# Kernel optimization log

Measured on AMD Instinct MI355X. Metric: run time of the kernel, lower is better.

The kernel has to match this reference:

```python
import jax, jax.numpy as jnp
from jax import lax
import numpy as np

D_MODEL = 1024
BATCH = 32
SEQ = 256
DEPTH = 2
DEC_BATCH = 4
DEC_SEQ = 1024

GRID_W = 64
CHUNK = 16
N_EVEN = (DEPTH + 1) // 2
N_ODD = DEPTH // 2
EPS = 1e-6
H_A = 4
DK_A = 128
DV_A = 128
H_B = 4
DK_B = 64
DV_B = 128
GLA_RANK = 16
GLA_GATE_NORM = 16.0
H_C = 8
DK_C = 128
DV_C = 128
ROPE_BASE = 10000.0

W_A = H_A * DV_A
W_B = H_B * DV_B
W_EVEN = W_A + W_B
W_ODD = H_C * DV_C
EVEN_SPLITS = [H_A * DK_A, W_A, H_A * DK_A, H_A * DK_A, W_A, H_B * DK_B, H_B * DK_B, W_B, W_B, GLA_RANK, GLA_RANK]
EVEN_SPLIT_IDX = np.cumsum(EVEN_SPLITS)[:-1].tolist()
D_IN_EVEN = int(sum(EVEN_SPLITS))
ODD_SPLIT_IDX = [H_C * DK_C, 2 * H_C * DK_C, 2 * H_C * DK_C + W_ODD]
D_IN_ODD = 2 * H_C * DK_C + 2 * W_ODD


def rms_norm(x, w):
    xf = x.astype(jnp.float32)
    y = xf * lax.rsqrt(jnp.mean(xf * xf, axis=-1, keepdims=True) + EPS)
    return (y * w.astype(jnp.float32)).astype(x.dtype)


def group_rms_norm(o, w):
    b, t, h, v = o.shape
    of = o.astype(jnp.float32)
    y = of * lax.rsqrt(jnp.mean(of * of, axis=-1, keepdims=True) + EPS)
    return y.reshape(b, t, h * v) * w.astype(jnp.float32)


def grid_angles(T):
    rows = T // GRID_W
    t_row = jnp.repeat(jnp.arange(rows), GRID_W).astype(jnp.float32)
    t_col = jnp.tile(jnp.arange(GRID_W), rows).astype(jnp.float32)
    half = DK_C // 2
    inv = ROPE_BASE ** (-jnp.arange(0, half, 2, dtype=jnp.float32) / half)
    ang_r = t_row[:, None] * inv
    ang_c = t_col[:, None] * inv
    ang = jnp.concatenate([ang_r, ang_r, ang_c, ang_c], axis=-1)
    return jnp.cos(ang), jnp.sin(ang)


def apply_grid_rope(x, cos, sin):
    half = DK_C // 2
    qd = half // 2
    def rot(a):
        return jnp.concatenate([-a[..., qd:], a[..., :qd]], axis=-1)
    xr = jnp.concatenate([rot(x[..., :half]), rot(x[..., half:])], axis=-1)
    return x * cos[None, :, None, :] + xr * sin[None, :, None, :]


def chunk_gated_linear(q, k, v, log_g, s0):
    f32 = jnp.float32
    q, k, v, log_g, s0 = (a.astype(f32) for a in (q, k, v, log_g, s0))
    b_, t, h, kd = q.shape
    n = t // CHUNK
    rs = lambda a: a.reshape(b_, n, CHUNK, h, a.shape[-1])
    qc, kc, vc, gc = rs(q), rs(k), rs(v), rs(log_g)
    bcum = jnp.cumsum(gc, axis=2)
    b_last = bcum[:, :, -1]
    causal = jnp.tril(jnp.ones((CHUNK, CHUNK), dtype=bool))
    diff = bcum[:, :, :, None] - bcum[:, :, None, :]
    decay = jnp.exp(jnp.where(causal[None, None, :, :, None, None], diff, -jnp.inf))
    if log_g.shape[-1] == 1:
        scores = jnp.einsum('bnthk,bnshk->bntsh', qc, kc) * decay[..., 0]
    else:
        scores = jnp.einsum('bnthk,bnshk,bntshk->bntsh', qc, kc, decay)
    o_intra = jnp.einsum('bntsh,bnshv->bnthv', scores, vc)
    q_dec = qc * jnp.exp(bcum)
    k_dec = kc * jnp.exp(b_last[:, :, None] - bcum)
    chunk_kv = jnp.einsum('bnshk,bnshv->bnhkv', k_dec, vc)
    g_chunk = jnp.exp(b_last)

    def step(S, inp):
        g_n, kv_n = inp
        return g_n[..., None] * S + kv_n, S

    s_final, s_prev = lax.scan(step, s0, (jnp.moveaxis(g_chunk, 1, 0), jnp.moveaxis(chunk_kv, 1, 0)))
    s_prev = jnp.moveaxis(s_prev, 0, 1)
    o_inter = jnp.einsum('bnthk,bnhkv->bnthv', q_dec, s_prev)
    o = (o_intra + o_inter).reshape(b_, t, h, v.shape[-1])
    return o, s_final


def bidir_scan(q, k_pair, v, lg_pair, s0):
    flip = lambda a: a[:, ::-1]
    o_f, s_f = chunk_gated_linear(q, k_pair[0], v, lg_pair[0], s0[:, 0])
    o_b, s_b = chunk_gated_linear(flip(q), flip(k_pair[1]), flip(v), flip(lg_pair[1]), s0[:, 1])
    return o_f + flip(o_b), jnp.stack([s_f, s_b], axis=1)


def even_mixer(h, s0_a, s0_b, lb, w_in, gk_w, gk_b, gn_w, w_out):
    b_, t, _ = h.shape
    p = h @ w_in
    aq, ai, af_f, af_b, ag, bq, bk, bv, bg, bl_f, bl_b = jnp.split(p, EVEN_SPLIT_IDX, axis=-1)
    hd = lambda a, nh: a.reshape(b_, t, nh, -1)
    lbf = lb.astype(jnp.float32)
    def log_forget(a):
        return jnp.logaddexp(jnp.log(lbf), jnp.log1p(-lbf) + jax.nn.log_sigmoid(a.astype(jnp.float32)))
    lf_f = hd(log_forget(af_f), H_A)
    lf_b = hd(log_forget(af_b), H_A)
    o_a, st_a = bidir_scan(hd(jax.nn.silu(aq), H_A), (-jnp.expm1(lf_f), -jnp.expm1(lf_b)),
                           hd(ai, H_A), (lf_f, lf_b), s0_a)
    def gla_log_gate(low, d):
        return jax.nn.log_sigmoid((low @ gk_w[d] + gk_b[d]).astype(jnp.float32)) / GLA_GATE_NORM
    kb = hd(bk, H_B)
    o_b, st_b = bidir_scan(hd(bq, H_B) * (DK_B ** -0.5), (kb, kb), hd(bv, H_B),
                           (hd(gla_log_gate(bl_f, 0), H_B), hd(gla_log_gate(bl_b, 1), H_B)), s0_b)
    o = jnp.concatenate([o_a, o_b], axis=2)
    o = group_rms_norm(o, gn_w).astype(h.dtype) * jax.nn.silu(jnp.concatenate([ag, bg], axis=-1))
    return o @ w_out, st_a, st_b


def odd_mixer(h, s0, decay_logit, w_in, gn_w, w_out, rope):
    b_, t, _ = h.shape
    p = h @ w_in
    q, k, v, g = jnp.split(p, ODD_SPLIT_IDX, axis=-1)
    q = q.reshape(b_, t, H_C, DK_C)
    k = k.reshape(b_, t, H_C, DK_C) * (DK_C ** -0.5)
    if rope is not None:
        q = apply_grid_rope(q, rope[0], rope[1])
        k = apply_grid_rope(k, rope[0], rope[1])
    lg = jax.nn.log_sigmoid(decay_logit.astype(jnp.float32))
    lg_f = jnp.broadcast_to(lg[0][:, None], (b_, t, H_C, 1))
    lg_b = jnp.broadcast_to(lg[1][:, None], (b_, t, H_C, 1))
    o, st = bidir_scan(q, (k, k), v.reshape(b_, t, H_C, DV_C), (lg_f, lg_b), s0)
    o = group_rms_norm(o, gn_w).astype(h.dtype) * jax.nn.silu(g)
    return o @ w_out, st


def setup_inputs(seed: int = 0) -> dict:
    key = jax.random.key(seed)
    ks = jax.random.split(key, 24)
    f32 = jnp.float32
    nrm = lambda k, shape, s: jax.random.normal(k, shape, f32) * s
    ret_init = jnp.asarray(np.log(2.0 ** (5.0 + np.arange(H_C)) - 1.0), dtype=f32)
    return {
        "x_prompt": nrm(ks[0], (BATCH, SEQ, D_MODEL), 1.0),
        "x_sample": nrm(ks[1], (DEC_BATCH, DEC_SEQ, D_MODEL), 1.0),
        "state_hgrn": nrm(ks[2], (DEC_BATCH, N_EVEN, 2, H_A, DK_A, DV_A), 0.5),
        "state_gla": nrm(ks[3], (DEC_BATCH, N_EVEN, 2, H_B, DK_B, DV_B), 0.5),
        "state_ret": nrm(ks[4], (DEC_BATCH, N_ODD, 2, H_C, DK_C, DV_C), 1.0),
        "c": nrm(ks[5], (DEC_BATCH, D_MODEL), 1.0),
        "c_ctx": nrm(ks[6], (D_MODEL,), 1.0),
        "norm_w": 1.0 + nrm(ks[7], (DEPTH, D_MODEL), 0.02),
        "ada_w": nrm(ks[8], (DEPTH, D_MODEL, 3 * D_MODEL), 0.5 * D_MODEL ** -0.5),
        "ada_b": nrm(ks[9], (DEPTH, 3 * D_MODEL), 0.02),
        "w_in_even": nrm(ks[10], (N_EVEN, D_MODEL, D_IN_EVEN), D_MODEL ** -0.5),
        "hgrn_lb": nrm(ks[11], (N_EVEN + 1, H_A * DK_A), 0.5),
        "gla_gk_w": nrm(ks[12], (N_EVEN, 2, GLA_RANK, H_B * DK_B), GLA_RANK ** -0.5),
        "gla_gk_b": nrm(ks[13], (N_EVEN, 2, H_B * DK_B), 0.02),
        "gn_even": 1.0 + nrm(ks[14], (N_EVEN, W_EVEN), 0.02),
        "w_out_even": nrm(ks[15], (N_EVEN, W_EVEN, D_MODEL), W_EVEN ** -0.5),
        "w_in_odd": nrm(ks[16], (N_ODD, D_MODEL, D_IN_ODD), D_MODEL ** -0.5),
        "ret_decay": ret_init[None, None, :] + nrm(ks[17], (N_ODD, 2, H_C), 0.1),
        "gn_odd": 1.0 + nrm(ks[18], (N_ODD, W_ODD), 0.02),
        "w_out_odd": nrm(ks[19], (N_ODD, W_ODD, D_MODEL), W_ODD ** -0.5),
        "final_norm_w": 1.0 + nrm(ks[20], (D_MODEL,), 0.02),
    }


def reference(x_prompt, x_sample, state_hgrn, state_gla, state_ret, c, c_ctx, norm_w, ada_w, ada_b,
              w_in_even, hgrn_lb, gla_gk_w, gla_gk_b, gn_even, w_out_even, w_in_odd, ret_decay, gn_odd,
              w_out_odd, final_norm_w):
    f32 = jnp.float32
    b_ctx = x_prompt.shape[0]
    lbs = jnp.cumsum(jax.nn.softmax(hgrn_lb.astype(f32), axis=0), axis=0)
    cond_ctx = jax.nn.silu(c_ctx)[None, None, :]
    cond_lat = jax.nn.silu(c)[:, None, :]
    rope = grid_angles(x_sample.shape[1])
    x_c, x_l = x_prompt, x_sample
    new_hgrn, new_gla, new_ret = [], [], []
    for l in range(DEPTH):
        i = l // 2
        sh_c, sc_c, g_c = jnp.split(cond_ctx @ ada_w[l] + ada_b[l], 3, axis=-1)
        sh_l, sc_l, g_l = jnp.split(cond_lat @ ada_w[l] + ada_b[l], 3, axis=-1)
        h_c = rms_norm(x_c, norm_w[l]) * (1.0 + sc_c) + sh_c
        h_l = rms_norm(x_l, norm_w[l]) * (1.0 + sc_l) + sh_l
        if l % 2 == 0:
            z_a = jnp.zeros((b_ctx, 2, H_A, DK_A, DV_A), f32)
            z_b = jnp.zeros((b_ctx, 2, H_B, DK_B, DV_B), f32)
            out_c, st_a, st_b = even_mixer(h_c, z_a, z_b, lbs[i], w_in_even[i], gla_gk_w[i], gla_gk_b[i],
                                           gn_even[i], w_out_even[i])
            out_l, _, _ = even_mixer(h_l, state_hgrn[:, i], state_gla[:, i], lbs[i], w_in_even[i],
                                     gla_gk_w[i], gla_gk_b[i], gn_even[i], w_out_even[i])
            new_hgrn.append(st_a)
            new_gla.append(st_b)
        else:
            z_c = jnp.zeros((b_ctx, 2, H_C, DK_C, DV_C), f32)
            out_c, st_c = odd_mixer(h_c, z_c, ret_decay[i], w_in_odd[i], gn_odd[i], w_out_odd[i], None)
            out_l, _ = odd_mixer(h_l, state_ret[:, i], ret_decay[i], w_in_odd[i], gn_odd[i], w_out_odd[i], rope)
            new_ret.append(st_c)
        x_c = x_c + g_c * out_c
        x_l = x_l + g_l * out_l
    y_prompt = rms_norm(x_c, final_norm_w)
    y_sample = rms_norm(x_l, final_norm_w)
    new_state_hgrn = jnp.stack(new_hgrn, axis=1)
    new_state_gla = jnp.stack(new_gla, axis=1)
    new_state_ret = jnp.stack(new_ret, axis=1)
    return (y_prompt, y_sample, new_state_hgrn, new_state_gla, new_state_ret)
```

## Files before the change

kernel.hip:

```cpp
#include <hip/hip_runtime.h>
#include <hip/hip_cooperative_groups.h>
#include <cstdio>
namespace cg = cooperative_groups;

#define DI __device__ __forceinline__
#define LAS __attribute__((address_space(3)))
typedef unsigned short bf16_t;
typedef short bf16x8 __attribute__((ext_vector_type(8)));
typedef short s16x4 __attribute__((ext_vector_type(4)));
typedef float f32x4 __attribute__((ext_vector_type(4)));
typedef unsigned u32x4 __attribute__((ext_vector_type(4)));
typedef unsigned u32x2 __attribute__((ext_vector_type(2)));
typedef _Float16 f16x8 __attribute__((ext_vector_type(8)));

constexpr int TCTX = 8192, TALL = 12288;
constexpr size_t OFF_BTIN0 = 0, OFF_BTOUT0 = 8454144, OFF_BTIN1 = 10551296, OFF_BTOUT1 = 18939904, OFF_MODP = 21037056,
                 OFF_MOD = 22020096, OFF_ROPE = 22142976, OFF_A = 22159360, OFF_P = 47325184, OFF_GG = OFF_P + 75497472,
                 OFF_LG = 147988480, OFF_OF = 198320128, OFF_OB = 223485952, OFF_D0 = OFF_LG + 25165824, OFF_BAR = 248651776, WS_NEED = 248651776 + 16384;
constexpr size_t OUT_HGRN = 12582912, OUT_GLA = 16777216, OUT_RET = 18874368;

struct Params {
  const float *x_prompt, *x_sample, *state_hgrn, *state_gla, *state_ret, *c, *c_ctx, *norm_w, *ada_w, *ada_b, *w_in_even, *hgrn_lb,
      *gla_gk_w, *gla_gk_b, *gn_even, *w_out_even, *w_in_odd, *ret_decay, *gn_odd, *w_out_odd, *final_norm_w;
  float* out;
  unsigned char* ws;
};

typedef float f32x2 __attribute__((ext_vector_type(2)));
typedef __bf16 bf16v2 __attribute__((ext_vector_type(2)));
DI unsigned cvt_pk_bf16(float lo, float hi) { const f32x2 v = {lo, hi}; const bf16v2 b = __builtin_convertvector(v, bf16v2); return __builtin_bit_cast(unsigned, b); }
DI int opaque_i(int x) { asm volatile("" : "+v"(x)); return x; }
DI float bf_lo(unsigned u) { return __uint_as_float(u << 16); }
DI float bf_hi(unsigned u) { return __uint_as_float(u & 0xffff0000u); }
DI float silu_f(float x) { return x * __builtin_amdgcn_rcpf(1.0f + __expf(-x)); }
DI float logsigmoid_f(float x) { return fminf(x, 0.f) - __logf(1.0f + __expf(-fabsf(x))); }
DI void unpack8(const u32x4& u, float* f) {
  f[0] = bf_lo(u.x); f[1] = bf_hi(u.x); f[2] = bf_lo(u.y); f[3] = bf_hi(u.y); f[4] = bf_lo(u.z); f[5] = bf_hi(u.z); f[6] = bf_lo(u.w); f[7] = bf_hi(u.w);
}
DI u32x4 pack8(const float* f) { u32x4 w; w.x = cvt_pk_bf16(f[0], f[1]); w.y = cvt_pk_bf16(f[2], f[3]); w.z = cvt_pk_bf16(f[4], f[5]); w.w = cvt_pk_bf16(f[6], f[7]); return w; }
DI float wave_sum(float v) {
#pragma unroll
  for (int o = 32; o >= 1; o >>= 1) v += __shfl_xor(v, o);
  return v;
}

#define XB_TMO      128
#define XB_XCNT(j)  (256  + 64 * (j))
#define XB_XSUB(j)  (1280 + 64 * (j))
#define XB_XGEN(j)  (2304 + 64 * (j))
#define XB_TOP      3328
#define XB_TOPGEN   3392
#define XCD_BAR_WORDS 3456
#define XB_SPIN_CAP (1u << 18)
DI unsigned xb_ld(unsigned* p) { return __hip_atomic_load(p, __ATOMIC_RELAXED, __HIP_MEMORY_SCOPE_AGENT); }
DI unsigned xb_add(unsigned* p, unsigned v) { return __hip_atomic_fetch_add(p, v, __ATOMIC_RELAXED, __HIP_MEMORY_SCOPE_AGENT); }
DI unsigned xb_xcc_id() { return (unsigned)__builtin_amdgcn_s_getreg((3 << 11) | 20) & 0xFu; }
#define XB_SPIN(cond, bar) do { unsigned _sp = 0; while (cond) { __builtin_amdgcn_s_sleep(1); \
    if ((++_sp & 255u) == 0u) { if (xb_ld(&(bar)[XB_TMO])) break; if (_sp > XB_SPIN_CAP) { atomicAdd(&(bar)[XB_TMO], 1u); break; } } } } while (0)
struct XcdBarrier { unsigned* bar; unsigned x; volatile LAS unsigned* st; };
DI XcdBarrier xcd_barrier_post(unsigned* bar, volatile LAS unsigned* st) {
  XcdBarrier b; b.bar = bar; b.x = xb_xcc_id(); b.st = st;
  if (threadIdx.x == 0) (void)xb_add(&bar[XB_XCNT(b.x)], 1u);
  return b;
}
DI void xcd_barrier_complete(unsigned* bar, unsigned x, unsigned& nloc, unsigned& nx) {
  const unsigned G = gridDim.x * gridDim.y * gridDim.z;
  unsigned sum, cnt, mine, sp = 0u;
  for (;;) {
    sum = 0u; cnt = 0u; mine = 0u;
#pragma unroll
    for (unsigned j = 0; j < 16; ++j) { const unsigned c = xb_ld(&bar[XB_XCNT(j)]); sum += c; cnt += (c > 0u) ? 1u : 0u; mine = (j == x) ? c : mine; }
    if (sum == G) break;
    __builtin_amdgcn_s_sleep(1);
    if ((++sp & 255u) == 0u) { if (xb_ld(&bar[XB_TMO])) break; if (sp > XB_SPIN_CAP) { atomicAdd(&bar[XB_TMO], 1u); break; } }
  }
  nloc = mine > 0u ? mine : 1u; nx = cnt > 0u ? cnt : 1u;
}
DI void xcd_barrier(const XcdBarrier& b) {
  asm volatile("s_waitcnt vmcnt(0)" ::: "memory");
  __syncthreads();
  if (threadIdx.x == 0) {
    unsigned* bar = b.bar;
    __builtin_amdgcn_s_waitcnt(0);
    unsigned nloc = b.st[0], nx = b.st[1];
    if (nloc == 0u) { xcd_barrier_complete(bar, b.x, nloc, nx); b.st[0] = nloc; b.st[1] = nx; }
    const unsigned old = xb_add(&bar[XB_XSUB(b.x)], 1u);
    const unsigned gen = old / nloc;
    if (old + 1u == (gen + 1u) * nloc) {
      __builtin_amdgcn_fence(__ATOMIC_RELEASE, "agent");
      asm volatile("s_waitcnt vmcnt(0)" ::: "memory");
      const unsigned og = xb_add(&bar[XB_TOP], 1u);
      const unsigned tg = og / nx;
      if (og + 1u == (tg + 1u) * nx) xb_add(&bar[XB_TOPGEN], 1u);
      else XB_SPIN(xb_ld(&bar[XB_TOPGEN]) == tg, bar);
      __builtin_amdgcn_fence(__ATOMIC_ACQUIRE, "agent");
      xb_add(&bar[XB_XGEN(b.x)], 1u);
      asm volatile("s_waitcnt vmcnt(0)" ::: "memory");
    } else {
      XB_SPIN(xb_ld(&bar[XB_XGEN(b.x)]) == gen, bar);
      __builtin_amdgcn_fence(__ATOMIC_ACQUIRE, "agent");
      asm volatile("s_waitcnt vmcnt(0)" ::: "memory");
    }
  }
  __syncthreads();
}

namespace pg8 {
constexpr int BM = 256, BK = 64, HALF = 128, HTB = HALF * BK * 2, STAGE_BYTES = 8 * HTB, NXCD = 8, WGM = 8;
DI int lds_byte(int r, int c) { const int st = (r >> 4) * 2 + (c >> 5), rr = r & 15, cc = c & 31, ob = rr * 64 + cc * 2; return st * 1024 + (ob ^ (((ob >> 9) & 1) << 5)); }
DI void stage_rc(int b, int& R, int& C) { const int st = b / 1024, sb = b % 1024, swz = sb ^ (((sb >> 9) & 1) << 5); R = (st >> 1) * 16 + swz / 64; C = (st & 1) * 32 + (swz % 64) / 2; }
DI int perm32(int rho) { const int n = rho >> 4, i = rho & 15; return 8 * (i >> 2) + 4 * n + (i & 3); }
struct Unit { int pm, pn; };
struct Gemm { const bf16_t* A; const bf16_t* Bt; int M, N, K; };
struct StaticOrder {
  int nM, nN, nwg, G, c;
  DI void init(int M, int N, int G_, int c_) { nM = M / BM; nN = N / BM; nwg = nM * nN; G = G_; c = c_; }
  DI bool next(int i, Unit& u) const {
    const long L = (long)i * G + c; if (L >= nwg) return false;
    int wgid = (int)L; { const int q = nwg / NXCD, r = nwg % NXCD, xcd = wgid % NXCD, off = wgid / NXCD; wgid = (xcd < r ? xcd * (q + 1) : r * (q + 1) + (xcd - r) * q) + off; }
    const int nig = WGM * nN, gid = wgid / nig, fm = gid * WGM, gsz = (nM - fm) < WGM ? (nM - fm) : WGM;
    u.pm = fm + ((wgid % nig) % gsz); u.pn = (wgid % nig) / gsz; return true;
  }
};

template <class Epi>
DI void gemm_phase(LAS unsigned char* lds, const Gemm g, const StaticOrder& S, const Epi& E) {
  const int tid = opaque_i((int)threadIdx.x), wid = __builtin_amdgcn_readfirstlane(tid >> 6), lane = tid & 63, wr = wid >> 2, wc = wid & 3, fr = lane & 15, fq = lane >> 4;
  const int K = g.K, nt = K / BK;
  unsigned voffA[2], voffB[2];
#pragma unroll
  for (int i = 0; i < 2; ++i) { int R, C; stage_rc(tid * 16 + i * 8192, R, C); const int Rb = Epi::PERM ? ((R & ~31) + perm32(R & 31)) : R;
    voffA[i] = (unsigned)(R * K + C) * 2u; voffB[i] = (unsigned)(Rb * K + C) * 2u; }
  const size_t kstep = (size_t)(BK * 2);
  const size_t hstep = (size_t)HALF * K * 2;
  const size_t tstep = 2 * hstep;
  const unsigned ldsw = (unsigned)wid * 1024u;
  const int aoff = lds_byte(wr * 64 + fr, fq * 8), boff = lds_byte(wc * 32 + fr, fq * 8);
#define PG8_SA(b, h) (((b) * 2 + (h)) * HTB)
#define PG8_SB(b, h) ((4 + (b) * 2 + (h)) * HTB)
#define PG8_STAGE(bufoff, gbase, voff) do { _Pragma("unroll") for (int _i = 0; _i < 2; ++_i) \
        __builtin_amdgcn_global_load_lds((const unsigned*)((const char*)(gbase) + (voff)[_i]), (LAS unsigned*)(lds + (bufoff) + ldsw + _i * 8192), 16, 0, 0); } while (0)
#define PG8_LDA(dst, b, h) do { _Pragma("unroll") for (int m = 0; m < 4; ++m) _Pragma("unroll") for (int k = 0; k < 2; ++k) dst[m][k] = *(const LAS bf16x8*)(lds + PG8_SA(b, h) + aoff + m * 2048 + k * 1024); } while (0)
#define PG8_LDB(dst, b, h) do { _Pragma("unroll") for (int n = 0; n < 2; ++n) _Pragma("unroll") for (int k = 0; k < 2; ++k) dst[n][k] = *(const LAS bf16x8*)(lds + PG8_SB(b, h) + boff + n * 2048 + k * 1024); } while (0)
#define PG8_MMA(ai, bj, At, Bt) do { __builtin_amdgcn_s_setprio(1); _Pragma("unroll") for (int m = 0; m < 4; ++m) _Pragma("unroll") for (int n = 0; n < 2; ++n) _Pragma("unroll") for (int k = 0; k < 2; ++k) \
        acc[ai][bj][m][n] = __builtin_amdgcn_mfma_f32_16x16x32_bf16(Bt[n][k], At[m][k], acc[ai][bj][m][n], 0, 0, 0); __builtin_amdgcn_s_setprio(0); } while (0)
#define PG8_WAIT_V(n) asm volatile("s_waitcnt vmcnt(" #n ")" ::: "memory")
#define PG8_WAIT_L(n) asm volatile("s_waitcnt lgkmcnt(" #n ")" ::: "memory")
#define PG8_BAR __builtin_amdgcn_s_barrier()
#define PG8_SCHED __builtin_amdgcn_sched_barrier(0)
  Unit cur, nxt; int ui = 0;
  if (!S.next(0, cur)) return;
  f32x4 acc[2][2][4][2];
#pragma unroll
  for (int a = 0; a < 2; ++a)
#pragma unroll
    for (int b = 0; b < 2; ++b)
#pragma unroll
      for (int m = 0; m < 4; ++m)
#pragma unroll
        for (int n = 0; n < 2; ++n) acc[a][b][m][n] = (f32x4){0.f, 0.f, 0.f, 0.f};
  bf16x8 At[4][2], B0[2][2], B1[2][2];
  const char* cA = (const char*)g.A + (size_t)cur.pm * tstep; const char* cB = (const char*)g.Bt + (size_t)cur.pn * tstep;
  PG8_STAGE(PG8_SB(0, 0), cB, voffB); PG8_STAGE(PG8_SA(0, 0), cA, voffA); PG8_STAGE(PG8_SB(0, 1), cB + hstep, voffB); PG8_STAGE(PG8_SA(0, 1), cA + hstep, voffA);
  if (wr == 1) PG8_BAR;
  PG8_WAIT_V(4); PG8_BAR;
  PG8_STAGE(PG8_SB(1, 0), cB + kstep, voffB); PG8_STAGE(PG8_SA(1, 0), cA + kstep, voffA); PG8_STAGE(PG8_SB(1, 1), cB + hstep + kstep, voffB);
  PG8_WAIT_V(6); PG8_BAR;
  for (;;) {
    const bool has_next = S.next(ui + 1, nxt);
    const char* nA = has_next ? (const char*)g.A + (size_t)nxt.pm * tstep : cA; const char* nB = has_next ? (const char*)g.Bt + (size_t)nxt.pn * tstep : cB;
    for (int t = 0; t < nt; t += 2) {
// ... 490 lines not shown
      for (int pp = 0; pp < NP; ++pp) {
        const bf16x8 kf0 = ld_frag(KI + r16 * QS + 32 * pp + 4 * g), kf1 = ld_frag(KI + (16 + r16) * QS + 32 * pp + 4 * g);
        sc00 = MFMA16(kf0, qf[0][pp], sc00); sc01 = MFMA16(kf0, qf[1][pp], sc01); sc11 = MFMA16(kf1, qf[1][pp], sc11);
      }
#pragma unroll
      for (int i = 0; i < 4; ++i) if (4 * g + i > r16) { sc00[i] = 0.f; sc11[i] = 0.f; }
      const f32x4 z4 = (f32x4){0.f, 0.f, 0.f, 0.f};
      const bf16x8 pf0 = pack_frag(sc00, z4), pf1 = pack_frag(sc01, sc11);
      f32x4 o0 = MFMA16(vfrag, pf0, z4), o1 = MFMA16(vfrag, pf1, z4);
#pragma unroll
      for (int pp = 0; pp < NP; ++pp) {
        f32x4 e0, e1;
        e0 = *(const f32x4*)(EV + 128 + 32 * pp + 4 * g); e1 = *(const f32x4*)(EV + 128 + 32 * pp + 16 + 4 * g);
        const bf16x8 sf = pack_frag(accS[2 * pp] * e0, accS[2 * pp + 1] * e1);
        o0 = MFMA16(sf, qf[0][pp], o0); o1 = MFMA16(sf, qf[1][pp], o1);
      }
#pragma unroll
      for (int kt = 0; kt < NKT; ++kt) {
        f32x4 eb;
        eb = *(const f32x4*)(EV + 16 * kt + 4 * g);
        const bf16x8 kdf = ld_frag_tr(KDm + (4 * g + tq) * QS + 16 * kt + 4 * tp, 16 * QS);
        accS[kt] = MFMA16(kdf, vfrag, accS[kt] * eb);
      }
      {
        const int t0 = tb + r16, t1 = tb + 16 + r16;
        const int tok0 = dir ? Tlen - 1 - t0 : t0, tok1 = dir ? Tlen - 1 - t1 : t1;
        u32x2 w0, w1; w0.x = cvt_pk_bf16(o0[0], o0[1]); w0.y = cvt_pk_bf16(o0[2], o0[3]); w1.x = cvt_pk_bf16(o1[0], o1[1]); w1.y = cvt_pk_bf16(o1[2], o1[3]);
        *(u32x2*)(O + (size_t)(rowbase + tok0) * 1024 + 16 * wid + 4 * g) = w0;
        *(u32x2*)(O + (size_t)(rowbase + tok1) * 1024 + 16 * wid + 4 * g) = w1;
      }
    }
  };
  issue_loads(0, LA);
  issue_loads(1, LB);
  for (int n = 0; n < nsteps; n += 2) { step(n, LA); step(n + 1, LB); }
  if (sout) {
#pragma unroll
    for (int kt = 0; kt < NKT; ++kt)
#pragma unroll
      for (int i = 0; i < 4; ++i) __builtin_nontemporal_store(accS[kt][i], sout + (size_t)(16 * kt + 4 * g + i) * 128 + jcol);
  }
  __syncthreads();
}


struct LoadSet3 { u32x4 q, k, v; };
DI int ret_lrow(int pk) { const int pp = pk >> 1; return 64 * (pp >> 5) + (pp & 31) + 32 * (pk & 1); }
DI void scan_unit_ret(unsigned char* shm, const bf16_t* Pq, const bf16_t* Pk, const bf16_t* Pv, float lgs, const float* s0, float* sout, bf16_t* O,
                      int rowbase, int Tlen, int dir, const float* sdummy) {
  constexpr int QS = 136, NP = 4, NKT = 8, PS = 4096, BUFB = 3 * 8704;
  const int tid = opaque_i((int)threadIdx.x), wid = tid >> 6, lane = tid & 63, r16 = lane & 15, g = lane >> 4;
  const int ei = tid >> 4, c8 = (tid & 15) * 8;
  const int jcol = 16 * wid + r16;
  f32x4 accS[NKT];
#pragma unroll
  for (int kt = 0; kt < NKT; ++kt)
#pragma unroll
    for (int i = 0; i < 4; ++i) { const float sv = (s0 ? s0 : sdummy)[(size_t)ret_lrow(16 * kt + 4 * g + i) * 128 + jcol]; accS[kt][i] = s0 ? sv : 0.f; }
  f32x4 dm, d01; float cs[8];
#pragma unroll
  for (int i = 0; i < 4; ++i) { const int dd = r16 - 4 * g - i; dm[i] = dd >= 0 ? __expf((float)dd * lgs) : 0.f; d01[i] = __expf((float)(16 + dd) * lgs); }
#pragma unroll
  for (int j = 0; j < 8; ++j) cs[j] = __expf((float)(31 - (16 * (j >> 2) + 4 * g + (j & 3))) * lgs);
  const float ct0 = __expf((float)(r16 + 1) * lgs), ct1 = __expf((float)(r16 + 17) * lgs), eb = __expf(32.0f * lgs);
  const int nsteps = Tlen >> 5;
  LoadSet3 LA, LB;
  auto issue_loads = [&](int n, LoadSet3& X) {
    const int tok = dir ? Tlen - 1 - (32 * n + ei) : 32 * n + ei;
    const size_t ro = (size_t)(rowbase + tok) * PS + c8;
    X.q = *(const u32x4*)(Pq + ro); X.k = *(const u32x4*)(Pk + ro); X.v = *(const u32x4*)(Pv + ro);
  };
  auto step = [&](int n, LoadSet3& X) {
    const int tb = 32 * n;
    unsigned char* buf = shm + (n & 1) * BUFB;
    bf16_t* Qm = (bf16_t*)buf; bf16_t* Km = (bf16_t*)(buf + 8704); bf16_t* Vm = (bf16_t*)(buf + 17408);
    *(u32x4*)(Qm + ei * QS + c8) = X.q;
    *(u32x4*)(Km + ei * QS + c8) = X.k;
    *(u32x4*)(Vm + ei * QS + c8) = X.v;
    issue_loads(min(n + 2, nsteps - 1), X);
    __syncthreads();
    const int tq = r16 >> 2, tp = r16 & 3;
    const bf16x8 vfrag = ld_frag_tr(Vm + (4 * g + tq) * QS + 16 * wid + 4 * tp, 16 * QS);
    bf16x8 qf[2][NP];
#pragma unroll
    for (int tt = 0; tt < 2; ++tt)
#pragma unroll
      for (int pp = 0; pp < NP; ++pp) qf[tt][pp] = ld_frag(Qm + (16 * tt + r16) * QS + 32 * pp + 4 * g);
    f32x4 sc00 = (f32x4){0.f, 0.f, 0.f, 0.f}, sc01 = sc00, sc11 = sc00;
#pragma unroll
    for (int pp = 0; pp < NP; ++pp) {
      const bf16x8 kf0 = ld_frag(Km + r16 * QS + 32 * pp + 4 * g), kf1 = ld_frag(Km + (16 + r16) * QS + 32 * pp + 4 * g);
      sc00 = MFMA16(kf0, qf[0][pp], sc00); sc01 = MFMA16(kf0, qf[1][pp], sc01); sc11 = MFMA16(kf1, qf[1][pp], sc11);
    }
    const f32x4 z4 = (f32x4){0.f, 0.f, 0.f, 0.f};
    const bf16x8 pf0 = pack_frag(sc00 * dm, z4), pf1 = pack_frag(sc01 * d01, sc11 * dm);
    f32x4 o0 = MFMA16(vfrag, pf0, z4), o1 = MFMA16(vfrag, pf1, z4);
    f32x4 oi0 = z4, oi1 = z4;
#pragma unroll
    for (int pp = 0; pp < NP; ++pp) {
      const bf16x8 sf = pack_frag(accS[2 * pp], accS[2 * pp + 1]);
      oi0 = MFMA16(sf, qf[0][pp], oi0); oi1 = MFMA16(sf, qf[1][pp], oi1);
    }
    o0 += oi0 * ct0; o1 += oi1 * ct1;
    bf16x8 vsf;
    {
      float vv[8];
      unpack8(__builtin_bit_cast(u32x4, vfrag), vv);
#pragma unroll
      for (int j = 0; j < 8; ++j) vv[j] *= cs[j];
      vsf = __builtin_bit_cast(bf16x8, pack8(vv));
    }
#pragma unroll
    for (int kt = 0; kt < NKT; ++kt) {
      const bf16x8 kdf = ld_frag_tr(Km + (4 * g + tq) * QS + 16 * kt + 4 * tp, 16 * QS);
      accS[kt] = MFMA16(kdf, vsf, accS[kt] * eb);
    }
    {
      const int t0 = tb + r16, t1 = tb + 16 + r16;
      const int tok0 = dir ? Tlen - 1 - t0 : t0, tok1 = dir ? Tlen - 1 - t1 : t1;
      u32x2 w0, w1; w0.x = cvt_pk_bf16(o0[0], o0[1]); w0.y = cvt_pk_bf16(o0[2], o0[3]); w1.x = cvt_pk_bf16(o1[0], o1[1]); w1.y = cvt_pk_bf16(o1[2], o1[3]);
      *(u32x2*)(O + (size_t)(rowbase + tok0) * 1024 + 16 * wid + 4 * g) = w0;
      *(u32x2*)(O + (size_t)(rowbase + tok1) * 1024 + 16 * wid + 4 * g) = w1;
    }
  };
  issue_loads(0, LA);
  issue_loads(1, LB);
  for (int n = 0; n < nsteps; n += 2) { step(n, LA); step(n + 1, LB); }
  if (sout) {
#pragma unroll
    for (int kt = 0; kt < NKT; ++kt)
#pragma unroll
      for (int i = 0; i < 4; ++i) __builtin_nontemporal_store(accS[kt][i], sout + (size_t)ret_lrow(16 * kt + 4 * g + i) * 128 + jcol);
  }
  __syncthreads();
}

DI int scan_unit_id(int k, int bid, int nb) {
  if (nb == 256) {
    if (bid < 64) return k == 0 ? bid : -1;
    const int j = bid - 64;
    if (k == 0) return 64 + j;
    if (k == 1) return 64 + 192 + j;
    if (k == 2 && j < 128) return 64 + 384 + j;
    return -1;
  }
  const int u = bid + k * nb;
  return u < 576 ? u : -1;
}

DI void phase_scan(const Params& p, int layer, unsigned char* shm) {
  const int bid = blockIdx.x, nb = gridDim.x;
  bf16_t* OF = (bf16_t*)(p.ws + OFF_OF); bf16_t* OB = (bf16_t*)(p.ws + OFF_OB);
  const bf16_t* P = (const bf16_t*)(p.ws + OFF_P);
  for (int k = 0;; ++k) {
    const int u = scan_unit_id(k, bid, nb);
    if (u < 0) break;
    const bool lat = u < 64;
    const int v = lat ? u : u - 64;
    if (layer == 0) {
      const int half = lat ? 32 : 256;
      const bool gla = v >= half;
      const int idx = gla ? v - half : v;
      const int b = idx >> 3, h = (idx >> 1) & 3, d = idx & 1;
      const int rowbase = lat ? TCTX + b * 1024 : b * 256, Tlen = lat ? 1024 : 256;
      bf16_t* O = (d ? OB : OF);
      if (!gla) {
        const float* s0 = lat ? p.state_hgrn + (size_t)((b * 2 + d) * 4 + h) * 16384 : nullptr;
        float* so = lat ? nullptr : p.out + OUT_HGRN + (size_t)((b * 2 + d) * 4 + h) * 16384;
        scan_unit<128, T_HGRN>(shm, P + h * 128, nullptr, P + 512 + h * 128, 3072, (const _Float16*)(p.ws + OFF_LG) + d * 512 + h * 128, 1024, 0.f, s0, so,
                               O + h * 128, rowbase, Tlen, d, p.state_hgrn, false);
      } else {
        const float* s0 = lat ? p.state_gla + (size_t)((b * 2 + d) * 4 + h) * 8192 : nullptr;
        float* so = lat ? nullptr : p.out + OUT_GLA + (size_t)((b * 2 + d) * 4 + h) * 8192;
        scan_unit<64, T_GLA>(shm, P + 1536 + h * 64, P + 1792 + h * 64, P + 2048 + h * 128, 3072, (const _Float16*)(p.ws + OFF_GG) + d * 256 + h * 64, 512, 0.f,
                             s0, so, O + 512 + h * 128, rowbase, Tlen, d, p.state_hgrn, false);
      }
    } else {
      const int b = v >> 4, h = (v >> 1) & 7, d = v & 1;
      const int rowbase = lat ? TCTX + b * 1024 : b * 256, Tlen = lat ? 1024 : 256;
      const float* s0 = lat ? p.state_ret + (size_t)((b * 2 + d) * 8 + h) * 16384 : nullptr;
      float* so = lat ? nullptr : p.out + OUT_RET + (size_t)((b * 2 + d) * 8 + h) * 16384;
      const float lgs = logsigmoid_f(p.ret_decay[d * 8 + h]);
      scan_unit_ret(shm, P + h * 128, P + 1024 + h * 128, P + 2048 + h * 128, lgs, s0, so, (d ? OB : OF) + h * 128, rowbase, Tlen, d, p.state_ret);
    }
  }
  if (layer == 0) {
    const bool sp = (nb == 256);
    const int slot = sp ? bid - 64 : bid, nsl = sp ? 192 : nb;
    if (slot >= 0) {
      prep_layer1(p, shm, slot, nsl);
      mod_partials(p, 1, slot * 8 + ((int)threadIdx.x >> 6), nsl * 8);
    }
  }
}

DI void phase_combine(const Params& p, int layer) {
  const int tid = opaque_i((int)threadIdx.x), nb = gridDim.x, bid = blockIdx.x, wid = tid >> 6, lane = tid & 63, gw = bid * 8 + wid, nw = nb * 8;
  const bf16_t* OF = (const bf16_t*)(p.ws + OFF_OF); const bf16_t* OB = (const bf16_t*)(p.ws + OFF_OB);
  const bf16_t* P = (const bf16_t*)(p.ws + OFF_P);
  bf16_t* A = (bf16_t*)(p.ws + OFF_A);
  const float* gn = layer == 0 ? p.gn_even : p.gn_odd;
  const int c0 = lane * 16;
  float gnv[16];
#pragma unroll
  for (int i = 0; i < 16; ++i) gnv[i] = gn[c0 + i];
  for (int rb = gw; rb < TALL; rb += 6 * nw) {
    u32x4 rf[6][2], rbk[6][2], rg[6][2];
#pragma unroll
    for (int j = 0; j < 6; ++j) {
      const int r = min(rb + j * nw, TALL - 1);
      const bf16_t* gp = layer == 0 ? P + (size_t)r * 3072 + (c0 < 512 ? 1024 + c0 : 2048 + c0) : P + (size_t)r * 4096 + 3072 + c0;
      rf[j][0] = *(const u32x4*)(OF + (size_t)r * 1024 + c0); rf[j][1] = *(const u32x4*)(OF + (size_t)r * 1024 + c0 + 8);
      rbk[j][0] = *(const u32x4*)(OB + (size_t)r * 1024 + c0); rbk[j][1] = *(const u32x4*)(OB + (size_t)r * 1024 + c0 + 8);
      rg[j][0] = *(const u32x4*)gp; rg[j][1] = *(const u32x4*)(gp + 8);
    }
#pragma unroll
    for (int j = 0; j < 6; ++j) {
      const int r = rb + j * nw;
      if (r < TALL) {
        float o[16], t[16], sg[16];
        unpack8(rf[j][0], o); unpack8(rf[j][1], o + 8); unpack8(rbk[j][0], t); unpack8(rbk[j][1], t + 8); unpack8(rg[j][0], sg); unpack8(rg[j][1], sg + 8);
        float ss = 0.f;
#pragma unroll
        for (int i = 0; i < 16; ++i) { o[i] += t[i]; ss += o[i] * o[i]; }
        ss += __shfl_xor(ss, 1); ss += __shfl_xor(ss, 2); ss += __shfl_xor(ss, 4);
        const float rstd = rsqrtf(ss * (1.0f / 128.0f) + 1e-6f);
#pragma unroll
        for (int i = 0; i < 16; ++i) o[i] = o[i] * rstd * gnv[i] * silu_f(sg[i]);
        *(u32x4*)(A + (size_t)r * 1024 + c0) = pack8(o);
        *(u32x4*)(A + (size_t)r * 1024 + c0 + 8) = pack8(o + 8);
      }
    }
  }
}

DI void phase_final_norm(const Params& p) {
  const int tid = opaque_i((int)threadIdx.x), nb = gridDim.x, bid = blockIdx.x, wid = tid >> 6, lane = tid & 63, gw = bid * 8 + wid, nw = nb * 8;
  f32x4 fw[4];
#pragma unroll
  for (int i = 0; i < 4; ++i) fw[i] = *(const f32x4*)(p.final_norm_w + lane * 4 + 256 * i);
  for (int rb = gw; rb < TALL; rb += 6 * nw) {
    f32x4 x[6][4];
#pragma unroll
    for (int j = 0; j < 6; ++j) {
      const int rr = min(rb + j * nw, TALL - 1);
      const float* row = rr < TCTX ? p.x_prompt + (size_t)rr * 1024 : p.x_sample + (size_t)(rr - TCTX) * 1024;
      const bf16_t* dp = (const bf16_t*)(p.ws + OFF_OF) + (size_t)rr * 1024 + lane * 4;
      const bf16_t* d0 = (const bf16_t*)(p.ws + OFF_D0) + (size_t)rr * 1024 + lane * 4;
#pragma unroll
      for (int i = 0; i < 4; ++i) {
        const u32x2 dv = *(const u32x2*)(dp + 256 * i), ev = *(const u32x2*)(d0 + 256 * i);
        x[j][i] = (__builtin_nontemporal_load((const f32x4*)(row + lane * 4 + 256 * i)) + (f32x4){bf_lo(ev.x), bf_hi(ev.x), bf_lo(ev.y), bf_hi(ev.y)}) + (f32x4){bf_lo(dv.x), bf_hi(dv.x), bf_lo(dv.y), bf_hi(dv.y)};
      }
    }
#pragma unroll
    for (int j = 0; j < 6; ++j) {
      const int r = rb + j * nw;
      if (r < TALL) {
        float* row = p.out + (size_t)r * 1024;
        float ss = 0.f;
#pragma unroll
        for (int i = 0; i < 4; ++i) ss += x[j][i][0] * x[j][i][0] + x[j][i][1] * x[j][i][1] + x[j][i][2] * x[j][i][2] + x[j][i][3] * x[j][i][3];
        ss = wave_sum(ss);
        const float rstd = rsqrtf(ss * (1.0f / 1024.0f) + 1e-6f);
#pragma unroll
        for (int i = 0; i < 4; ++i) __builtin_nontemporal_store(x[j][i] * rstd * fw[i], (f32x4*)(row + lane * 4 + 256 * i));
      }
    }
  }
}

#ifndef REP_P0
#define REP_P0 1
#endif
#ifndef REP_EW
#define REP_EW 1
#endif
#ifndef REP_IN
#define REP_IN 1
#endif
#ifndef REP_SCAN
#define REP_SCAN 1
#endif
#ifndef REP_OUT
#define REP_OUT 1
#endif
__global__ void __launch_bounds__(512, 2) fwd_megakernel(Params p) {
  extern __shared__ __attribute__((aligned(16))) unsigned char shm[];
  cg::grid_group grid = cg::this_grid();
  LAS unsigned char* lds = (LAS unsigned char*)shm;
  const bf16_t* A = (const bf16_t*)(p.ws + OFF_A);
  pg8::StaticOrder S;
  volatile LAS unsigned* xst = (volatile LAS unsigned*)(lds + 131072);
  if (threadIdx.x == 0) { xst[0] = 0u; xst[1] = 0u; }
  __syncthreads();
  const XcdBarrier xb = xcd_barrier_post((unsigned*)(p.ws + OFF_BAR), xst);
  if (p.ws == nullptr) grid.sync();

  for (int rep = 0; rep < REP_P0; ++rep) phase0(p, shm);
  phase0b_transposes(p, shm);
  xcd_barrier(xb);
  for (int rep = 0; rep < REP_EW; ++rep) phase_norm_mod(p, 0, false);
  xcd_barrier(xb);
  for (int rep = 0; rep < REP_IN; ++rep) {
  phase_tail(p, shm);
    pg8::Gemm g{A, (const bf16_t*)(p.ws + OFF_BTIN0), TALL, 4096, 1024};
    EpiIn0 E{(bf16_t*)(p.ws + OFF_P), (_Float16*)(p.ws + OFF_LG), p.hgrn_lb};
    S.init(TALL, 4096, (int)gridDim.x, (int)blockIdx.x);
    pg8::gemm_phase(lds, g, S, E);
  }
  xcd_barrier(xb);
  for (int rep = 0; rep < REP_SCAN; ++rep) phase_scan(p, 0, shm);
  xcd_barrier(xb);
  for (int rep = 0; rep < REP_EW; ++rep) phase_combine(p, 0);
  xcd_barrier(xb);
  for (int rep = 0; rep < REP_OUT; ++rep) {
    pg8::Gemm g{A, (const bf16_t*)(p.ws + OFF_BTOUT0), TALL, 1024, 1024};
    EpiOut E{(const float*)(p.ws + OFF_MOD), (bf16_t*)(p.ws + OFF_D0)};
    S.init(TALL, 1024, (int)gridDim.x, (int)blockIdx.x);
    pg8::gemm_phase(lds, g, S, E);
  }
  xcd_barrier(xb);
  phase_norm_mod(p, 1, true);
  xcd_barrier(xb);
  for (int rep = 0; rep < REP_IN; ++rep) {
    pg8::Gemm g{A, (const bf16_t*)(p.ws + OFF_BTIN1), TALL, 4096, 1024};
    EpiIn1 E{(bf16_t*)(p.ws + OFF_P), (const float*)(p.ws + OFF_ROPE)};
    S.init(TALL, 4096, (int)gridDim.x, (int)blockIdx.x);
    pg8::gemm_phase(lds, g, S, E);
  }
  xcd_barrier(xb);
  for (int rep = 0; rep < REP_SCAN; ++rep) phase_scan(p, 1, shm);
  xcd_barrier(xb);
  for (int rep = 0; rep < REP_EW; ++rep) phase_combine(p, 1);
  xcd_barrier(xb);
  {
    pg8::Gemm g{A, (const bf16_t*)(p.ws + OFF_BTOUT1), TALL, 1024, 1024};
    EpiOut E{(const float*)(p.ws + OFF_MOD) + 15360, (bf16_t*)(p.ws + OFF_OF)};
    S.init(TALL, 1024, (int)gridDim.x, (int)blockIdx.x);
    pg8::gemm_phase(lds, g, S, E);
  }
  xcd_barrier(xb);
  phase_final_norm(p);
}

extern "C" void kernel_launch(void* const* d_in, const int* in_sizes, int n_in, void* d_out, int out_size, void* d_ws, size_t ws_size,
                              hipStream_t stream) {
  constexpr size_t kDynLds = 131072 + 16;
  static int grid_blocks = 0;
  if (!grid_blocks) {
    int dev = 0, cus = 0, per_cu = 0;
    (void)hipGetDevice(&dev);
    (void)hipDeviceGetAttribute(&cus, hipDeviceAttributeMultiprocessorCount, dev);
    (void)hipFuncSetAttribute((const void*)fwd_megakernel, hipFuncAttributeMaxDynamicSharedMemorySize, (int)kDynLds);
    (void)hipOccupancyMaxActiveBlocksPerMultiprocessor(&per_cu, fwd_megakernel, 512, kDynLds);
    if (per_cu < 1) per_cu = 1;
    grid_blocks = cus * per_cu;
  }
  if (ws_size < WS_NEED) fprintf(stderr, "workspace too small: %zu < %zu\n", ws_size, (size_t)WS_NEED);
  Params p{};
  const float** pp = (const float**)&p;
  for (int i = 0; i < 21; ++i) pp[i] = (const float*)d_in[i];
  p.out = (float*)d_out;
  p.ws = (unsigned char*)d_ws;
  (void)hipMemsetAsync((unsigned char*)d_ws + OFF_BAR, 0, XCD_BAR_WORDS * 4, stream);
  void* args[] = {&p};
  hipError_t e = hipLaunchCooperativeKernel((void*)fwd_megakernel, dim3(grid_blocks), dim3(512), args, kDynLds, stream);
  if (e != hipSuccess) fprintf(stderr, "cooperative launch failed: %s (grid %d)\n", hipGetErrorString(e), grid_blocks);
}
```

Before: 616.3 us.

## Split latent HGRN2 scans across key-dim halves to rebalance scan phase

In the layer-0 scan phase on a 256-block grid, each latent HGRN2 scan unit (state 128x128, length 1024) is split into two units over halves of the key dimension. The second half writes its partial output to new workspace buffers, and the combine phase adds those partials back for latent rows. The block-to-unit mapping and the prep/mod slot assignment are reworked so the extra units and the context and GLA units spread more evenly over the grid. This targets the long latent scans that bound the phase's critical path, at the cost of extra global traffic, an added bf16 rounding of the partial sums, and more complex scheduling logic.

```diff
diff --git a/kernel.hip b/kernel.hip
--- a/kernel.hip
+++ b/kernel.hip
@@ -16,7 +16,7 @@
 constexpr int TCTX = 8192, TALL = 12288;
 constexpr size_t OFF_BTIN0 = 0, OFF_BTOUT0 = 8454144, OFF_BTIN1 = 10551296, OFF_BTOUT1 = 18939904, OFF_MODP = 21037056,
                  OFF_MOD = 22020096, OFF_ROPE = 22142976, OFF_A = 22159360, OFF_P = 47325184, OFF_GG = OFF_P + 75497472,
-                 OFF_LG = 147988480, OFF_OF = 198320128, OFF_OB = 223485952, OFF_D0 = OFF_LG + 25165824, OFF_BAR = 248651776, WS_NEED = 248651776 + 16384;
+                 OFF_LG = 147988480, OFF_OF = 198320128, OFF_OB = 223485952, OFF_D0 = OFF_LG + 25165824, OFF_BAR = 248651776, OFF_O2F = 248651776 + 65536, OFF_O2B = OFF_O2F + 8388608, WS_NEED = OFF_O2B + 8388608;
 constexpr size_t OUT_HGRN = 12582912, OUT_GLA = 16777216, OUT_RET = 18874368;
 
 struct Params {
@@ -813,19 +813,35 @@
   const int bid = blockIdx.x, nb = gridDim.x;
   bf16_t* OF = (bf16_t*)(p.ws + OFF_OF); bf16_t* OB = (bf16_t*)(p.ws + OFF_OB);
   const bf16_t* P = (const bf16_t*)(p.ws + OFF_P);
+  const bool ksplit = (layer == 0) && (nb == 256);
   for (int k = 0;; ++k) {
-    const int u = scan_unit_id(k, bid, nb);
-    if (u < 0) break;
-    const bool lat = u < 64;
-    const int v = lat ? u : u - 64;
+    bool lat, gla; int idx, kh = -1, u = 0, v = 0;
+    if (ksplit) {
+      if (bid < 64) { if (k > 0) break; lat = true; gla = false; idx = bid >> 1; kh = bid & 1; }
+      else if (bid < 96) { if (k > 0) break; lat = true; gla = true; idx = bid - 64; }
+      else {
+        const int s = bid - 96; lat = false;
+        if (k == 0) { gla = false; idx = s; }
+        else if (s < 96) { if (k == 1) { gla = false; idx = 160 + s; } else if (k == 2) { gla = true; idx = s; } else break; }
+        else { if (k == 1) { gla = true; idx = 96 + 2 * (s - 96); } else if (k == 2) { gla = true; idx = 97 + 2 * (s - 96); } else if (k == 3 && s < 128) { gla = true; idx = 224 + (s - 96); } else break; }
+      }
+    } else {
+      u = scan_unit_id(k, bid, nb);
+      if (u < 0) break;
+      lat = u < 64;
+      v = lat ? u : u - 64;
+      if (layer == 0) { const int half = lat ? 32 : 256; gla = v >= half; idx = gla ? v - half : v; } else { gla = false; idx = 0; }
+    }
     if (layer == 0) {
-      const int half = lat ? 32 : 256;
-      const bool gla = v >= half;
-      const int idx = gla ? v - half : v;
       const int b = idx >> 3, h = (idx >> 1) & 3, d = idx & 1;
       const int rowbase = lat ? TCTX + b * 1024 : b * 256, Tlen = lat ? 1024 : 256;
       bf16_t* O = (d ? OB : OF);
-      if (!gla) {
+      if (kh >= 0) {
+        const float* s0 = p.state_hgrn + (size_t)((b * 2 + d) * 4 + h) * 16384 + (size_t)kh * 64 * 128;
+        bf16_t* Oh = kh == 0 ? O : (bf16_t*)(p.ws + (d ? OFF_O2B : OFF_O2F)) - (size_t)TCTX * 1024;
+        scan_unit<64, T_HGRN>(shm, P + h * 128 + 64 * kh, nullptr, P + 512 + h * 128, 3072, (const _Float16*)(p.ws + OFF_LG) + d * 512 + h * 128 + 64 * kh, 1024, 0.f, s0, nullptr,
+                              Oh + h * 128, rowbase, Tlen, d, p.state_hgrn, false);
+      } else if (!gla) {
         const float* s0 = lat ? p.state_hgrn + (size_t)((b * 2 + d) * 4 + h) * 16384 : nullptr;
         float* so = lat ? nullptr : p.out + OUT_HGRN + (size_t)((b * 2 + d) * 4 + h) * 16384;
         scan_unit<128, T_HGRN>(shm, P + h * 128, nullptr, P + 512 + h * 128, 3072, (const _Float16*)(p.ws + OFF_LG) + d * 512 + h * 128, 1024, 0.f, s0, so,
@@ -847,7 +863,8 @@
   }
   if (layer == 0) {
     const bool sp = (nb == 256);
-    const int slot = sp ? bid - 64 : bid, nsl = sp ? 192 : nb;
+    int slot = bid; const int nsl = sp ? 192 : nb;
+    if (sp) { const int s = bid - 96; slot = bid < 64 ? bid : (bid < 96 ? -1 : (s < 96 ? 64 + s : (s >= 128 ? 160 + (s - 128) : -1))); }
     if (slot >= 0) {
       prep_layer1(p, shm, slot, nsl);
       mod_partials(p, 1, slot * 8 + ((int)threadIdx.x >> 6), nsl * 8);
@@ -865,11 +882,20 @@
   float gnv[16];
 #pragma unroll
   for (int i = 0; i < 16; ++i) gnv[i] = gn[c0 + i];
+  const bool ksplit = (layer == 0) && (gridDim.x == 256);
+  const bf16_t* O2F = (const bf16_t*)(p.ws + OFF_O2F) - (size_t)TCTX * 1024; const bf16_t* O2B = (const bf16_t*)(p.ws + OFF_O2B) - (size_t)TCTX * 1024;
   for (int rb = gw; rb < TALL; rb += 6 * nw) {
-    u32x4 rf[6][2], rbk[6][2], rg[6][2];
+    u32x4 rf[6][2], rbk[6][2], rg[6][2], x2f[2][2], x2b[2][2];
 #pragma unroll
     for (int j = 0; j < 6; ++j) {
       const int r = min(rb + j * nw, TALL - 1);
+      if (j >= 4) {
+        x2f[j - 4][0] = (u32x4){0u, 0u, 0u, 0u}; x2f[j - 4][1] = x2f[j - 4][0]; x2b[j - 4][0] = x2f[j - 4][0]; x2b[j - 4][1] = x2f[j - 4][0];
+        if (ksplit && c0 < 512) {
+          x2f[j - 4][0] = *(const u32x4*)(O2F + (size_t)r * 1024 + c0); x2f[j - 4][1] = *(const u32x4*)(O2F + (size_t)r * 1024 + c0 + 8);
+          x2b[j - 4][0] = *(const u32x4*)(O2B + (size_t)r * 1024 + c0); x2b[j - 4][1] = *(const u32x4*)(O2B + (size_t)r * 1024 + c0 + 8);
+        }
+      }
       const bf16_t* gp = layer == 0 ? P + (size_t)r * 3072 + (c0 < 512 ? 1024 + c0 : 2048 + c0) : P + (size_t)r * 4096 + 3072 + c0;
       rf[j][0] = *(const u32x4*)(OF + (size_t)r * 1024 + c0); rf[j][1] = *(const u32x4*)(OF + (size_t)r * 1024 + c0 + 8);
       rbk[j][0] = *(const u32x4*)(OB + (size_t)r * 1024 + c0); rbk[j][1] = *(const u32x4*)(OB + (size_t)r * 1024 + c0 + 8);
@@ -882,6 +908,15 @@
         float o[16], t[16], sg[16];
         unpack8(rf[j][0], o); unpack8(rf[j][1], o + 8); unpack8(rbk[j][0], t); unpack8(rbk[j][1], t + 8); unpack8(rg[j][0], sg); unpack8(rg[j][1], sg + 8);
         float ss = 0.f;
+        if (j >= 4) {
+          float e2[16];
+          unpack8(x2f[j - 4][0], e2); unpack8(x2f[j - 4][1], e2 + 8);
+#pragma unroll
+          for (int i = 0; i < 16; ++i) o[i] += e2[i];
+          unpack8(x2b[j - 4][0], e2); unpack8(x2b[j - 4][1], e2 + 8);
+#pragma unroll
+          for (int i = 0; i < 16; ++i) t[i] += e2[i];
+        }
 #pragma unroll
         for (int i = 0; i < 16; ++i) { o[i] += t[i]; ss += o[i] * o[i]; }
         ss += __shfl_xor(ss, 1); ss += __shfl_xor(ss, 2); ss += __shfl_xor(ss, 4);
```

Result: no change. 605.2 us (-1.8%).
